# Kernel tuning notes

Measured on AMD Instinct MI355X. Metric: run time of the kernel, lower is better.

The kernel has to match this reference:

```python
"""Hybrid autoregressive decoder trunk, DEPTH layers with parallel head groups (Hymba-style).

Each layer: RMSNorm -> one combined input projection whose columns are partitioned among
  (A) differential attention (4 heads, ALiBi, causal, swept in 128-query blocks),
  (B) sliding-window GQA (window 128) with learned per-head sinks and ALiBi, banded blocks,
  (C) RWKV-7 time mixing (token shift, data-dependent decay, generalized delta-rule state),
-> per-group outputs concatenated (512 + 512 + 1024 = D_MODEL) -> one output projection -> residual add;
then RMSNorm -> SwiGLU FFN -> residual add. One final RMSNorm.
Input x: (BATCH, SEQ, D_MODEL) float32. Output: (BATCH, SEQ, D_MODEL).
"""
import math
import jax, jax.numpy as jnp
from jax import lax
import numpy as np

D_MODEL = 2048
BATCH = 1
SEQ = 8192
DEPTH = 4

DIFF_HEADS = 4
DIFF_QK_DIM = 64
DIFF_V_DIM = 2 * DIFF_QK_DIM
DIFF_WIDTH = DIFF_HEADS * DIFF_V_DIM
DIFF_QK_COLS = DIFF_HEADS * 2 * DIFF_QK_DIM
SWA_Q_HEADS = 8
SWA_KV_HEADS = 2
SWA_GROUP = SWA_Q_HEADS // SWA_KV_HEADS
SWA_HEAD_DIM = 64
SWA_WINDOW = 128
SWA_WIDTH = SWA_Q_HEADS * SWA_HEAD_DIM
SWA_KV_COLS = SWA_KV_HEADS * SWA_HEAD_DIM
RWKV_HEADS = 16
RWKV_HEAD_DIM = 64
RWKV_WIDTH = RWKV_HEADS * RWKV_HEAD_DIM
DECAY_LORA = 96
ICLR_LORA = 96
GATE_LORA = 256
RWKV_COLS = 3 * RWKV_WIDTH + DECAY_LORA + ICLR_LORA + GATE_LORA

MIX_WIDTH = DIFF_WIDTH + SWA_WIDTH + RWKV_WIDTH
IN_COLS = 2 * DIFF_QK_COLS + DIFF_WIDTH + SWA_WIDTH + 2 * SWA_KV_COLS + RWKV_COLS
FFN_HIDDEN = (8 * D_MODEL + 3 * 256 - 1) // (3 * 256) * 256

ALIBI_HEADS = DIFF_HEADS + SWA_Q_HEADS
Q_BLOCK = 128
NORM_EPS = 1e-5
RWKV_GN_EPS = 64e-5
NEG_INF = -1e30


def _split(z, sizes):
    out, start = [], 0
    for s in sizes:
        out.append(z[..., start:start + s])
        start += s
    return out


def rms_norm(x, g):
    xf = x.astype(jnp.float32)
    y = xf * lax.rsqrt(jnp.mean(xf * xf, axis=-1, keepdims=True) + NORM_EPS)
    return (y * g.astype(jnp.float32)).astype(x.dtype)


def alibi_slopes():
    idx = jnp.arange(1, ALIBI_HEADS + 1, dtype=jnp.float32)
    m = jnp.exp2(-8.0 * idx / ALIBI_HEADS)
    diff_idx = np.arange(2, ALIBI_HEADS, 3)
    swa_idx = np.setdiff1d(np.arange(ALIBI_HEADS), diff_idx)
    return m[diff_idx], m[swa_idx]


def token_shift(h, mu):
    prev = jnp.pad(h, ((0, 0), (1, 0), (0, 0)))[:, :-1]
    return h + (prev - h) * mu


def diff_attention(q, k, v, lam, lambda_init, subln_g, slopes):
    b, t = q.shape[:2]
    nblk = t // Q_BLOCK
    qf = q.astype(jnp.float32) * (DIFF_QK_DIM ** -0.5)
    kf = k.astype(jnp.float32)
    vf = v.astype(jnp.float32)
    q_blocks = jnp.moveaxis(qf.reshape(b, nblk, Q_BLOCK, DIFF_HEADS, 2, DIFF_QK_DIM), 1, 0)
    kpos = jnp.arange(t)

    def one_block(args):
        q_blk, blk = args
        s = jnp.einsum('bqhcd,bkhcd->bhcqk', q_blk, kf)
        qpos = blk * Q_BLOCK + jnp.arange(Q_BLOCK)
        dist = qpos[:, None] - kpos[None, :]
        s = s - slopes[None, :, None, None, None] * dist.astype(jnp.float32)
        s = jnp.where(dist >= 0, s, NEG_INF)
        p = jax.nn.softmax(s, axis=-1)
        w = p[:, :, 0] - lam * p[:, :, 1]
        return jnp.einsum('bhqk,bkhe->bqhe', w, vf)

    o = lax.map(one_block, (q_blocks, jnp.arange(nblk)))
    o = jnp.moveaxis(o, 0, 1).reshape(b, t, DIFF_HEADS, DIFF_V_DIM)
    o = o * lax.rsqrt(jnp.mean(o * o, axis=-1, keepdims=True) + NORM_EPS)
    o = o * subln_g.astype(jnp.float32) * (1.0 - lambda_init)
    return o.reshape(b, t, DIFF_WIDTH)


def sliding_window_attention(q, k, v, sinks, slopes):
    b, t = q.shape[:2]
    W = SWA_WINDOW
    nb = t // W
    qb = (q.astype(jnp.float32) * (SWA_HEAD_DIM ** -0.5)).reshape(
        b, nb, W, SWA_KV_HEADS, SWA_GROUP, SWA_HEAD_DIM)

    def band(z):
        zb = z.astype(jnp.float32).reshape(b, nb, W, SWA_KV_HEADS, SWA_HEAD_DIM)
        prev = jnp.pad(zb, ((0, 0), (1, 0), (0, 0), (0, 0), (0, 0)))[:, :-1]
        return jnp.concatenate([prev, zb], axis=2)

    kw, vw = band(k), band(v)
    s = jnp.einsum('bnqhgd,bnkhd->bnhgqk', qb, kw)
    i = jnp.arange(W)
    j = jnp.arange(2 * W)
    dist = i[:, None] + W - j[None, :]
    key_abs = jnp.arange(nb)[:, None, None] * W - W + j[None, None, :]
    valid = (dist >= 0) & (dist < W) & (key_abs >= 0)
    bias = -slopes.reshape(SWA_KV_HEADS, SWA_GROUP)[:, :, None, None] * dist.astype(jnp.float32)
    s = jnp.where(valid[None, :, None, None], s + bias, NEG_INF)
    sink = jnp.broadcast_to(
        sinks.astype(jnp.float32).reshape(SWA_KV_HEADS, SWA_GROUP)[None, None, :, :, None, None],
        s.shape[:-1] + (1,))
    p = jax.nn.softmax(jnp.concatenate([s, sink], axis=-1), axis=-1)[..., :-1]
    o = jnp.einsum('bnhgqk,bnkhd->bnqhgd', p, vw)
    return o.reshape(b, t, SWA_WIDTH)


def wkv7_scan(r, w, k, v, a, bvec):
    b, t, H, N = r.shape

    def step(S, inp):
        r_t, w_t, k_t, v_t, a_t, b_t = inp
        sa = jnp.einsum('bhvk,bhk->bhv', S, a_t)
        S = S * w_t[:, :, None, :] + sa[..., None] * b_t[:, :, None, :] + v_t[..., None] * k_t[:, :, None, :]
        return S, jnp.einsum('bhvk,bhk->bhv', S, r_t)

    xs = tuple(jnp.moveaxis(z, 1, 0) for z in (r, w, k, v, a, bvec))
    S0 = jnp.zeros((b, H, N, N), jnp.float32)
    _, y = lax.scan(step, S0, xs)
    return jnp.moveaxis(y, 0, 1)


def rwkv7_time_mix(feats, w0, w2, a0, a2, g2, k_k, k_a, r_k, ln_w, ln_b):
    b, t = feats.shape[:2]
    H, N = RWKV_HEADS, RWKV_HEAD_DIM
    f32 = jnp.float32
    r, k, v, wl, al, gl = _split(feats.astype(f32),
                                 [RWKV_WIDTH] * 3 + [DECAY_LORA, ICLR_LORA, GATE_LORA])
    logw = -jax.nn.softplus(-(w0.astype(f32) + jnp.tanh(wl) @ w2.astype(f32))) - 0.5
    decay = jnp.exp(-jnp.exp(logw))
    a = jax.nn.sigmoid(a0.astype(f32) + al @ a2.astype(f32))
    g = jax.nn.sigmoid(gl) @ g2.astype(f32)

    def hs(z):
        return z.reshape(b, t, H, N)

    kk = hs(k * k_k.astype(f32))
    kk = kk / jnp.maximum(jnp.sqrt(jnp.sum(kk * kk, axis=-1, keepdims=True)), 1e-12)
    k = k * (1.0 + (a - 1.0) * k_a.astype(f32))
    r4, k4, v4, a4 = hs(r), hs(k), hs(v), hs(a)
    y = wkv7_scan(r4, hs(decay), k4, v4, -kk, kk * a4)
    mu = jnp.mean(y, axis=-1, keepdims=True)
    var = jnp.mean(jnp.square(y - mu), axis=-1, keepdims=True)
    y = ((y - mu) * lax.rsqrt(var + RWKV_GN_EPS)).reshape(b, t, RWKV_WIDTH)
    y = y * ln_w.astype(f32) + ln_b.astype(f32)
    bonus = jnp.sum(r4 * k4 * r_k.astype(f32), axis=-1, keepdims=True) * v4
    y = y + bonus.reshape(b, t, RWKV_WIDTH)
    return y * g


def setup_inputs(seed: int = 0) -> dict:
    key = jax.random.key(seed)
    ks = jax.random.split(key, 22)
    f32 = jnp.float32
    L = DEPTH

    def nrm(k, shape, scale):
        return jax.random.normal(k, shape, f32) * scale

    return {
        'x': nrm(ks[0], (BATCH, SEQ, D_MODEL), 1.0),
        'attn_norm_g': 1.0 + nrm(ks[1], (L, D_MODEL), 0.02),
        'w_in': nrm(ks[2], (L, D_MODEL, IN_COLS), D_MODEL ** -0.5),
        'diff_lambda': nrm(ks[3], (L, 4, DIFF_QK_DIM), 0.1),
        'diff_subln_g': 1.0 + nrm(ks[4], (L, DIFF_V_DIM), 0.02),
        'swa_sinks': nrm(ks[5], (L, SWA_Q_HEADS), 0.5),
        'rwkv_mu': jax.random.uniform(ks[6], (L, RWKV_COLS), f32),
        'rwkv_w0': jax.random.uniform(ks[7], (L, RWKV_WIDTH), f32, minval=-5.0, maxval=0.0),
        'rwkv_w2': nrm(ks[8], (L, DECAY_LORA, RWKV_WIDTH), 0.3 * DECAY_LORA ** -0.5),
        'rwkv_a0': nrm(ks[9], (L, RWKV_WIDTH), 0.2),
        'rwkv_a2': nrm(ks[10], (L, ICLR_LORA, RWKV_WIDTH), 0.3 * ICLR_LORA ** -0.5),
        'rwkv_g2': nrm(ks[11], (L, GATE_LORA, RWKV_WIDTH), GATE_LORA ** -0.5),
        'rwkv_k_k': 0.85 + nrm(ks[12], (L, RWKV_WIDTH), 0.02),
        'rwkv_k_a': 1.0 + nrm(ks[13], (L, RWKV_WIDTH), 0.02),
        'rwkv_r_k': nrm(ks[14], (L, RWKV_HEADS, RWKV_HEAD_DIM), 0.1),
        'rwkv_ln_w': 1.0 + nrm(ks[15], (L, RWKV_WIDTH), 0.02),
        'rwkv_ln_b': nrm(ks[16], (L, RWKV_WIDTH), 0.02),
        'w_out': nrm(ks[17], (L, MIX_WIDTH, D_MODEL), MIX_WIDTH ** -0.5),
        'ffn_norm_g': 1.0 + nrm(ks[18], (L, D_MODEL), 0.02),
        'w_gate_up': nrm(ks[19], (L, D_MODEL, 2 * FFN_HIDDEN), D_MODEL ** -0.5),
        'w_down': nrm(ks[20], (L, FFN_HIDDEN, D_MODEL), FFN_HIDDEN ** -0.5),
        'final_norm_g': 1.0 + nrm(ks[21], (D_MODEL,), 0.02),
    }


def reference(x, attn_norm_g, w_in, diff_lambda, diff_subln_g, swa_sinks, rwkv_mu,
              rwkv_w0, rwkv_w2, rwkv_a0, rwkv_a2, rwkv_g2, rwkv_k_k, rwkv_k_a, rwkv_r_k,
              rwkv_ln_w, rwkv_ln_b, w_out, ffn_norm_g, w_gate_up, w_down, final_norm_g):
    b, t, _ = x.shape
    diff_slopes, swa_slopes = alibi_slopes()
    for l in range(DEPTH):
        h = rms_norm(x, attn_norm_g[l])
        proj = h @ w_in[l]
        qa, ka, va, qb, kb, vb, rw = _split(
            proj, [DIFF_QK_COLS, DIFF_QK_COLS, DIFF_WIDTH, SWA_WIDTH, SWA_KV_COLS, SWA_KV_COLS, RWKV_COLS])

        lambda_init = 0.8 - 0.6 * math.exp(-0.3 * l)
        lamv = diff_lambda[l].astype(jnp.float32)
        lam = jnp.exp(jnp.sum(lamv[0] * lamv[1])) - jnp.exp(jnp.sum(lamv[2] * lamv[3])) + lambda_init
        ya = diff_attention(qa.reshape(b, t, DIFF_HEADS, 2, DIFF_QK_DIM),
                            ka.reshape(b, t, DIFF_HEADS, 2, DIFF_QK_DIM),
                            va.reshape(b, t, DIFF_HEADS, DIFF_V_DIM),
                            lam, lambda_init, diff_subln_g[l], diff_slopes)

        yb = sliding_window_attention(qb.reshape(b, t, SWA_Q_HEADS, SWA_HEAD_DIM),
                                      kb.reshape(b, t, SWA_KV_HEADS, SWA_HEAD_DIM),
                                      vb.reshape(b, t, SWA_KV_HEADS, SWA_HEAD_DIM),
                                      swa_sinks[l], swa_slopes)

        feats = token_shift(rw, rwkv_mu[l])
        yc = rwkv7_time_mix(feats, rwkv_w0[l], rwkv_w2[l], rwkv_a0[l], rwkv_a2[l], rwkv_g2[l],
                            rwkv_k_k[l], rwkv_k_a[l], rwkv_r_k[l], rwkv_ln_w[l], rwkv_ln_b[l])

        mix = jnp.concatenate([ya.astype(x.dtype), yb.astype(x.dtype), yc.astype(x.dtype)], axis=-1)
        x = x + mix @ w_out[l]

        h = rms_norm(x, ffn_norm_g[l])
        gate, up = _split(h @ w_gate_up[l], [FFN_HIDDEN, FFN_HIDDEN])
        x = x + (jax.nn.silu(gate) * up) @ w_down[l]
    return rms_norm(x, final_norm_g)
```

## Files before the change

### kernel.hip

```cpp
#include <hip/hip_runtime.h>
#include <hip/hip_cooperative_groups.h>
#include <cstdio>
#include <cstdint>
namespace cg = cooperative_groups;

#define LAS __attribute__((address_space(3)))
typedef unsigned short bf16_t;
typedef short bf16x8 __attribute__((ext_vector_type(8)));
typedef float f32x4 __attribute__((ext_vector_type(4)));
typedef float f32x2 __attribute__((ext_vector_type(2)));
typedef float f32x16 __attribute__((ext_vector_type(16)));
typedef unsigned u32x4 __attribute__((ext_vector_type(4)));
typedef unsigned u32x2 __attribute__((ext_vector_type(2)));
typedef __bf16 bf16x2_t __attribute__((ext_vector_type(2)));

constexpr int M = 8192, DM = 2048, INC = 5824, INCP = 5888, FF = 5632, GU = 11264, RW0 = 2304, RWC = 3520;
constexpr int NL = 4, NCH = 64, CL = 128;
constexpr float EPS = 1e-5f, LOG2E = 1.4426950408889634f;
constexpr float QSC = 0.125f * LOG2E;

constexpr size_t MiB = 1u << 20;
constexpr size_t SZ_WIN = (size_t)INCP * DM * 2, SZ_WOUT = (size_t)DM * DM * 2, SZ_WGU = (size_t)GU * DM * 2, SZ_WDN = (size_t)DM * FF * 2;
constexpr size_t SZ_W2T = 1024 * 128 * 2, SZ_G2T = 1024 * 256 * 2;
constexpr size_t LW_WIN = 0, LW_WOUT = LW_WIN + SZ_WIN, LW_WGU = LW_WOUT + SZ_WOUT, LW_WDN = LW_WGU + SZ_WGU, LW_W2T = LW_WDN + SZ_WDN,
                 LW_A2T = LW_W2T + SZ_W2T, LW_G2T = LW_A2T + SZ_W2T, LW_STRIDE = LW_G2T + SZ_G2T;
constexpr size_t SZ_F = (size_t)M * 1024 * 4;
constexpr size_t WS_CTL = 0, WS_W = 1 * MiB, WS_XB = WS_W + NL * LW_STRIDE, WS_PROJ = WS_XB + (size_t)M * DM * 2,
                 WS_VAT = WS_PROJ + (size_t)M * INCP * 2, WS_VBT = WS_VAT + (size_t)512 * M * 2, WS_AW = WS_VBT + (size_t)128 * M * 2,
                 WS_AA = WS_AW + (size_t)M * 128 * 2, WS_AG = WS_AA + (size_t)M * 128 * 2, WS_R = WS_AG + (size_t)M * 256 * 2,
                 WS_KR = WS_R + SZ_F, WS_V = WS_KR + SZ_F, WS_DEC = WS_V + SZ_F, WS_A = WS_DEC + SZ_F, WS_G = WS_A + SZ_F,
                 WS_KF = WS_G + SZ_F, WS_AN = WS_KF + SZ_F, WS_BB = WS_AN + SZ_F, WS_PB = WS_BB + SZ_F, WS_UB = WS_PB + SZ_F,
                 WS_SI = WS_UB + SZ_F, WS_OD = WS_SI + SZ_F, WS_ML = WS_OD + 4 * SZ_F, WS_KNP = WS_ML + (size_t)4 * M * 16 * 4, WS_MIX = WS_KNP + 65536, WS_SSQA = WS_MIX + (size_t)M * DM * 2,
                 WS_SSQB = WS_SSQA + (size_t)M * 32 * 4, WS_END = WS_SSQB + (size_t)M * 32 * 4;
constexpr size_t WS_H = WS_PROJ;
static_assert((size_t)M * FF * 2 <= (size_t)M * INCP * 2, "H overlay");

constexpr int LDS_BYTES = 147456;

struct Params { const float* in[22]; float* out; unsigned char* ws; };
typedef const __attribute__((address_space(4))) Params* KP;
__device__ __forceinline__ KP fresh_params() { KP k = (KP)__builtin_amdgcn_kernarg_segment_ptr(); asm volatile("" : "+s"(k)); return k; }

__device__ __forceinline__ unsigned cvtpk(float lo, float hi) { f32x2 v = {lo, hi}; bf16x2_t b = __builtin_convertvector(v, bf16x2_t); return __builtin_bit_cast(unsigned, b); }
__device__ __forceinline__ float bf2f(unsigned short b) { return __builtin_bit_cast(float, (unsigned)b << 16); }
__device__ __forceinline__ float bflo(unsigned w) { return __builtin_bit_cast(float, w << 16); }
__device__ __forceinline__ float bfhi(unsigned w) { return __builtin_bit_cast(float, w & 0xffff0000u); }
template <int CTRL> __device__ __forceinline__ float dppm(float v) { return __builtin_bit_cast(float, __builtin_amdgcn_mov_dpp(__builtin_bit_cast(int, v), CTRL, 0xF, 0xF, true)); }
__device__ __forceinline__ float xor16_sum(float v) { const unsigned b = __builtin_bit_cast(unsigned, v); auto rr = __builtin_amdgcn_permlane16_swap(b, b, false, false); return __builtin_bit_cast(float, (unsigned)rr[0]) + __builtin_bit_cast(float, (unsigned)rr[1]); }
__device__ __forceinline__ float xor32_sum(float v) { const unsigned b = __builtin_bit_cast(unsigned, v); auto rr = __builtin_amdgcn_permlane32_swap(b, b, false, false); return __builtin_bit_cast(float, (unsigned)rr[0]) + __builtin_bit_cast(float, (unsigned)rr[1]); }
__device__ __forceinline__ float xor32_max(float v) { const unsigned b = __builtin_bit_cast(unsigned, v); auto rr = __builtin_amdgcn_permlane32_swap(b, b, false, false); return fmaxf(__builtin_bit_cast(float, (unsigned)rr[0]), __builtin_bit_cast(float, (unsigned)rr[1])); }
__device__ __forceinline__ float row16_sum(float v) { v += dppm<0xB1>(v); v += dppm<0x4E>(v); v += dppm<0x141>(v); v += dppm<0x140>(v); return v; }
__device__ __forceinline__ float wave_sum(float v) { return xor32_sum(xor16_sum(row16_sum(v))); }
__device__ __forceinline__ float dpp_xor1(float v) { return __builtin_bit_cast(float, __builtin_amdgcn_mov_dpp(__builtin_bit_cast(int, v), 0xB1, 0xF, 0xF, true)); }
__device__ __forceinline__ float dpp_xor2(float v) { return __builtin_bit_cast(float, __builtin_amdgcn_mov_dpp(__builtin_bit_cast(int, v), 0x4E, 0xF, 0xF, true)); }
__device__ __forceinline__ float quad_sum(float v) { v += dpp_xor1(v); v += dpp_xor2(v); return v; }
__device__ __forceinline__ float sigmoidf_(float x) { return 1.0f / (1.0f + __expf(-x)); }

__device__ __forceinline__ int fresh_tid(int wave0) { unsigned z = 0u; asm volatile("" : "+v"(z)); int t = wave0 * 64 + (int)__builtin_amdgcn_mbcnt_hi(~0u, __builtin_amdgcn_mbcnt_lo(~0u, z)); asm volatile("" : "+v"(t)); return t; }

__device__ __forceinline__ float row_rstd(const float* ssq, int row, int fq) {
    const float* pp = ssq + (size_t)row * 32 + 8 * fq; const f32x4 a = *(const f32x4*)pp, b = *(const f32x4*)(pp + 4);
    float s = ((a[0] + a[1]) + (a[2] + a[3])) + ((b[0] + b[1]) + (b[2] + b[3]));
    s = xor32_sum(xor16_sum(s));
    return rsqrtf(s * (1.0f / DM) + EPS);
}

namespace pg8 {
constexpr int BM = 256, BK = 64, HALF = 128, HTB = HALF * BK * 2, STAGE_BYTES = 8 * HTB, NXCD = 8, WGM = 8;
__host__ __device__ __forceinline__ int lds_byte(int r, int c) { const int st = (r >> 4) * 2 + (c >> 5), rr = r & 15, cc = c & 31, ob = rr * 64 + cc * 2; return st * 1024 + (ob ^ (((ob >> 9) & 1) << 5)); }
__host__ __device__ __forceinline__ void stage_rc(int b, int& R, int& C) { const int st = b / 1024, sb = b % 1024, swz = sb ^ (((sb >> 9) & 1) << 5); R = (st >> 1) * 16 + swz / 64; C = (st & 1) * 32 + (swz % 64) / 2; }
__host__ __device__ __forceinline__ int perm32(int rho) { const int n = rho >> 4, i = rho & 15; return 8 * (i >> 2) + 4 * n + (i & 3); }
struct Unit { int pm, pn; };
struct Gemm { const bf16_t* A; const bf16_t* Bt; int M, N, K; };
struct StaticOrder {
    int nM, nN, nwg, G, c;
    __host__ __device__ void init(int M_, int N_, int G_, int c_) { nM = M_ / BM; nN = N_ / BM; nwg = nM * nN; G = G_; c = c_; }
    __host__ __device__ bool next(int i, Unit& u) const {
        const long L = (long)i * G + c; if (L >= nwg) return false;
        int wgid = (int)L; { const int q = nwg / NXCD, r = nwg % NXCD, xcd = wgid % NXCD, off = wgid / NXCD; wgid = (xcd < r ? xcd * (q + 1) : r * (q + 1) + (xcd - r) * q) + off; }
        const int nig = WGM * nN, gid = wgid / nig, fm = gid * WGM, gsz = (nM - fm) < WGM ? (nM - fm) : WGM;
        u.pm = fm + ((wgid % nig) % gsz); u.pn = (wgid % nig) / gsz; return true;
    }
};

template <class Epi, class Sched, bool ALIGN_EPI, bool SP2>
__device__ __forceinline__ void gemm_phase(LAS unsigned char* lds, const Gemm g, const Sched& S, const Epi& E, const int tid) {
    const int wid = __builtin_amdgcn_readfirstlane(tid >> 6), lane = tid & 63, wr = wid >> 2, wc = wid & 3, fr = lane & 15, fq = lane >> 4;
    const int K = g.K, nt = K / BK;
    unsigned voffA[2], voffB[2];
#pragma unroll
    for (int i = 0; i < 2; ++i) { int R, C; stage_rc(tid * 16 + i * 8192, R, C); const int Rb = Epi::PERM ? ((R & ~31) + perm32(R & 31)) : R;
        voffA[i] = (unsigned)(R * K + C) * 2u; voffB[i] = (unsigned)(Rb * K + C) * 2u; }
    const size_t kstep = (size_t)(BK * 2);
    const size_t hstep = (size_t)HALF * K * 2;
    const size_t tstep = 2 * hstep;
    const unsigned ldsw = (unsigned)wid * 1024u;
    const int aoff = lds_byte(wr * 64 + fr, fq * 8), boff = lds_byte(wc * 32 + fr, fq * 8);
#define PG8_SA(b, h) (((b) * 2 + (h)) * HTB)
#define PG8_SB(b, h) ((4 + (b) * 2 + (h)) * HTB)
#define PG8_STAGE(bufoff, gbase, voff) do { _Pragma("unroll") for (int _i = 0; _i < 2; ++_i) \
        __builtin_amdgcn_global_load_lds((const unsigned*)((const char*)(gbase) + (voff)[_i]), (LAS unsigned*)(lds + (bufoff) + ldsw + _i * 8192), 16, 0, 0); } while (0)
#define PG8_LDA(dst, b, h) do { _Pragma("unroll") for (int m = 0; m < 4; ++m) _Pragma("unroll") for (int k = 0; k < 2; ++k) dst[m][k] = *(const LAS bf16x8*)(lds + PG8_SA(b, h) + aoff + m * 2048 + k * 1024); } while (0)
#define PG8_LDB(dst, b, h) do { _Pragma("unroll") for (int n = 0; n < 2; ++n) _Pragma("unroll") for (int k = 0; k < 2; ++k) dst[n][k] = *(const LAS bf16x8*)(lds + PG8_SB(b, h) + boff + n * 2048 + k * 1024); } while (0)
#define PG8_MMA(ai, bj, At, Bt) do { __builtin_amdgcn_s_setprio(1); _Pragma("unroll") for (int m = 0; m < 4; ++m) _Pragma("unroll") for (int n = 0; n < 2; ++n) _Pragma("unroll") for (int k = 0; k < 2; ++k) \
        acc[ai][bj][m][n] = __builtin_amdgcn_mfma_f32_16x16x32_bf16(Bt[n][k], At[m][k], acc[ai][bj][m][n], 0, 0, 0); __builtin_amdgcn_s_setprio(0); } while (0)
#define PG8_WAIT_V(n) asm volatile("s_waitcnt vmcnt(" #n ")" ::: "memory")
#define PG8_WAIT_L(n) asm volatile("s_waitcnt lgkmcnt(" #n ")" ::: "memory")
#define PG8_BAR __builtin_amdgcn_s_barrier()
#define PG8_SCHED __builtin_amdgcn_sched_barrier(0)
// ... 67 lines not shown
#pragma unroll
            for (int b = 0; b < 2; ++b)
#pragma unroll
                for (int m = 0; m < 4; ++m)
#pragma unroll
                    for (int n = 0; n < 2; ++n) acc[a][b][m][n] = (f32x4){0.f, 0.f, 0.f, 0.f};
        cur = nxt; cA = nA; cB = nB; ++ui;
        if constexpr (ALIGN_EPI) { if (wr == 1) PG8_BAR; }
    }
    PG8_WAIT_V(0);
    if constexpr (!ALIGN_EPI) { if (wr == 0) PG8_BAR; }
    PG8_BAR;
#undef PG8_SA
#undef PG8_SB
#undef PG8_STAGE
#undef PG8_LDA
#undef PG8_LDB
#undef PG8_MMA
#undef PG8_WAIT_V
#undef PG8_WAIT_L
#undef PG8_BAR
#undef PG8_SCHED
}

struct EpiProj {
    static constexpr bool PERM = true;
    bf16_t* O; int ldc; const float* ssq;
    __device__ __forceinline__ void operator()(const f32x4 (&acc)[2][2][4][2], const Unit& u, int wr, int wc, int fr, int fq) const {
        const int row0 = u.pm * BM + wr * 64 + fr, col0 = u.pn * BM + wc * 32 + 8 * fq;
#pragma unroll
        for (int ai = 0; ai < 2; ++ai)
#pragma unroll
            for (int m = 0; m < 4; ++m) { const int row = row0 + ai * HALF + m * 16; const float rs = row_rstd(ssq, row, fq);
                bf16_t* rowp = O + (size_t)row * ldc + col0;
#pragma unroll
                for (int bj = 0; bj < 2; ++bj) { const f32x4 v0 = acc[ai][bj][m][0] * rs, v1 = acc[ai][bj][m][1] * rs;
                    u32x4 w; w.x = cvtpk(v0[0], v0[1]); w.y = cvtpk(v0[2], v0[3]); w.z = cvtpk(v1[0], v1[1]); w.w = cvtpk(v1[2], v1[3]);
                    *(u32x4*)(rowp + bj * HALF) = w; } }
    }
};
struct EpiSwiGLU {
    static constexpr bool PERM = true;
    bf16_t* O; const float* ssq;
    __device__ __forceinline__ void operator()(const f32x4 (&acc)[2][2][4][2], const Unit& u, int wr, int wc, int fr, int fq) const {
        const int row0 = u.pm * BM + wr * 64 + fr, col0 = u.pn * HALF + wc * 32 + 8 * fq;
#pragma unroll
        for (int ai = 0; ai < 2; ++ai)
#pragma unroll
            for (int m = 0; m < 4; ++m) { const int row = row0 + ai * HALF + m * 16; const float rs = row_rstd(ssq, row, fq);
                float h[8];
#pragma unroll
                for (int n = 0; n < 2; ++n)
#pragma unroll
                    for (int j = 0; j < 4; ++j) { const float gt = acc[ai][0][m][n][j] * rs, up = acc[ai][1][m][n][j] * rs; h[n * 4 + j] = gt * up / (1.0f + __expf(-gt)); }
                u32x4 w; w.x = cvtpk(h[0], h[1]); w.y = cvtpk(h[2], h[3]); w.z = cvtpk(h[4], h[5]); w.w = cvtpk(h[6], h[7]);
                *(u32x4*)(O + (size_t)row * FF + col0) = w; }
    }
};
struct EpiResid {
    static constexpr bool PERM = false;
    float* X; bf16_t* XB; float* ssq;
    __device__ __forceinline__ void operator()(const f32x4 (&acc)[2][2][4][2], const Unit& u, int wr, int wc, int fr, int fq) const {
        const int row0 = u.pm * BM + wr * 64 + fr, col0 = u.pn * BM + wc * 32 + 4 * fq;
#pragma unroll
        for (int ai = 0; ai < 2; ++ai)
#pragma unroll
            for (int m = 0; m < 4; ++m) { const int row = row0 + ai * HALF + m * 16; const size_t off = (size_t)row * DM + col0; float ss = 0.f;
#pragma unroll
                for (int bj = 0; bj < 2; ++bj)
#pragma unroll
                    for (int n = 0; n < 2; ++n) { const size_t o = off + bj * HALF + n * 16; const f32x4 xv = *(const f32x4*)(X + o) + acc[ai][bj][m][n];
                        *(f32x4*)(X + o) = xv; u32x2 w; w.x = cvtpk(xv[0], xv[1]); w.y = cvtpk(xv[2], xv[3]); *(u32x2*)(XB + o) = w;
                        ss += (xv[0] * xv[0] + xv[1] * xv[1]) + (xv[2] * xv[2] + xv[3] * xv[3]); }
                ss = xor32_sum(xor16_sum(ss));
                if (fq == 0) ssq[(size_t)row * 32 + u.pn * 4 + wc] = ss; }
    }
};
template <int MODE> struct EpiLora {
    static constexpr bool PERM = false;
    float* O; const float* bias;
    __device__ __forceinline__ void operator()(const f32x4 (&acc)[2][2][4][2], const Unit& u, int wr, int wc, int fr, int fq) const {
        const int row0 = u.pm * BM + wr * 64 + fr, col0 = u.pn * BM + wc * 32 + 4 * fq;
#pragma unroll
        for (int bj = 0; bj < 2; ++bj)
#pragma unroll
            for (int n = 0; n < 2; ++n) { const int col = col0 + bj * HALF + n * 16;
                f32x4 bv = (f32x4){0.f, 0.f, 0.f, 0.f}; if (MODE != 2) bv = *(const f32x4*)(bias + col);
#pragma unroll
                for (int ai = 0; ai < 2; ++ai)
#pragma unroll
                    for (int m = 0; m < 4; ++m) { const int row = row0 + ai * HALF + m * 16; f32x4 v = acc[ai][bj][m][n] + bv;
                        if (MODE == 0) {
#pragma unroll
                            for (int j = 0; j < 4; ++j) { const float z = -v[j]; const float sp = fmaxf(z, 0.f) + log1pf(__expf(-fabsf(z))); v[j] = __expf(-__expf(-sp - 0.5f)); }
                        } else if (MODE == 1) {
#pragma unroll
                            for (int j = 0; j < 4; ++j) v[j] = sigmoidf_(v[j]);
                        }
                        *(f32x4*)(O + (size_t)row * 1024 + col) = v; } }
    }
};
}

template <int MAP>
__device__ __forceinline__ void transpose_item(const float* W, int K, int N, bf16_t* WT, const float* gk, LAS float* scr, int item, int lane) {
    const int nblk = N / 32, kb = item / nblk, nb = item % nblk, k0 = 64 * kb, n0 = 32 * nb;
    float v[32];
    const float* wp = W + (size_t)(k0 + (lane >> 5)) * N + n0 + (lane & 31);
#pragma unroll
    for (int i = 0; i < 32; ++i) v[i] = __builtin_nontemporal_load(wp + (size_t)(2 * i) * N);
    const int c = lane & 7;
    f32x4 g0 = (f32x4){1.f, 1.f, 1.f, 1.f}, g1 = g0;
    if (gk) { g0 = *(const f32x4*)(gk + k0 + 8 * c); g1 = *(const f32x4*)(gk + k0 + 8 * c + 4); }
#pragma unroll
    for (int i = 0; i < 32; ++i) scr[(2 * i + (lane >> 5)) * 33 + (lane & 31)] = v[i];
    asm volatile("s_waitcnt lgkmcnt(0)" ::: "memory");
#pragma unroll
    for (int j = 0; j < 4; ++j) { const int n = n0 + (lane >> 3) + 8 * j; const LAS float* s = scr + (8 * c) * 33 + (n - n0);
        float sc = 1.f; int drow = n;
        if (MAP == 0) { if (n < 512 || (n >= 1536 && n < 2048)) sc = QSC; }
        if (MAP == 1) { const int hn = n < FF ? n : n - FF; drow = (hn >> 7) * 256 + (n < FF ? 0 : 128) + (hn & 127); }
        const f32x4 h0 = g0 * sc, h1 = g1 * sc;
        u32x4 o; o.x = cvtpk(s[0 * 33] * h0[0], s[1 * 33] * h0[1]); o.y = cvtpk(s[2 * 33] * h0[2], s[3 * 33] * h0[3]); o.z = cvtpk(s[4 * 33] * h1[0], s[5 * 33] * h1[1]); o.w = cvtpk(s[6 * 33] * h1[2], s[7 * 33] * h1[3]);
        *(u32x4*)(WT + (size_t)drow * K + k0 + 8 * c) = o; }
    asm volatile("s_waitcnt lgkmcnt(0)" ::: "memory");
}

constexpr int I_IN = (DM / 64) * (INC / 32), I_OUT = (DM / 64) * (DM / 32), I_GU = (DM / 64) * (GU / 32), I_DN = (FF / 64) * (DM / 32);
constexpr int CONV_ITEMS = I_IN + I_OUT + I_GU + I_DN;
__device__ __forceinline__ void convert_item(KP p, int l, int r, LAS float* scr, int lane) {
    unsigned char* wb = p->ws + WS_W + (size_t)l * LW_STRIDE;
    if (r < I_IN) { transpose_item<0>(p->in[2] + (size_t)l * DM * INC, DM, INC, (bf16_t*)(wb + LW_WIN), p->in[1] + l * DM, scr, r, lane); return; } r -= I_IN;
    if (r < I_OUT) { transpose_item<2>(p->in[17] + (size_t)l * DM * DM, DM, DM, (bf16_t*)(wb + LW_WOUT), nullptr, scr, r, lane); return; } r -= I_OUT;
    if (r < I_GU) { transpose_item<1>(p->in[19] + (size_t)l * DM * GU, DM, GU, (bf16_t*)(wb + LW_WGU), p->in[18] + l * DM, scr, r, lane); return; } r -= I_GU;
    transpose_item<2>(p->in[20] + (size_t)l * FF * DM, FF, DM, (bf16_t*)(wb + LW_WDN), nullptr, scr, r, lane);
}

__device__ __forceinline__ void phase0(KP p, LAS unsigned char* lds, int gw, int NGW, int wave, int lane) {
    LAS float* scr = (LAS float*)(lds + wave * 16384);
    for (int it = gw; it < CONV_ITEMS; it += NGW) convert_item(p, 0, it, scr, lane);
    const int gt = gw * 64 + lane, NGT = NGW * 64;
    for (int l = 0; l < NL; ++l) {
        unsigned char* wb = p->ws + WS_W + (size_t)l * LW_STRIDE;
        bf16_t* w2t = (bf16_t*)(wb + LW_W2T); bf16_t* a2t = (bf16_t*)(wb + LW_A2T); bf16_t* g2t = (bf16_t*)(wb + LW_G2T);
        const float* w2 = p->in[8] + (size_t)l * 96 * 1024; const float* a2 = p->in[10] + (size_t)l * 96 * 1024; const float* g2 = p->in[11] + (size_t)l * 256 * 1024;
        for (int i = gt; i < 1024 * 128; i += NGT) { const int n = i >> 7, k = i & 127;
            w2t[i] = (bf16_t)(cvtpk(k < 96 ? w2[k * 1024 + n] : 0.f, 0.f) & 0xffff); a2t[i] = (bf16_t)(cvtpk(k < 96 ? a2[k * 1024 + n] : 0.f, 0.f) & 0xffff); }
// ... 58 lines not shown
    }
    {   LAS float* kr = (LAS float*)(lds + 8 * 8448);
        if ((lane & 7) == 0) kr[wave * 8 + (lane >> 3)] = knmax;
        __syncthreads();
        if (wave == 0 && lane < 8) { float m = kr[lane];
#pragma unroll
            for (int w2 = 1; w2 < 8; ++w2) m = fmaxf(m, kr[w2 * 8 + lane]);
            ((float*)(p->ws + WS_KNP))[(size_t)(gw >> 3) * 8 + lane] = m; }
        __syncthreads(); }
}

__device__ __forceinline__ void phase_prep2(KP p, int l, int gw, int NGW, int lane) {
    const float* KR = (const float*)(p->ws + WS_KR); const float* A = (const float*)(p->ws + WS_A);
    float* KF = (float*)(p->ws + WS_KF); float* AN = (float*)(p->ws + WS_AN); float* BB = (float*)(p->ws + WS_BB);
    const float* k_k = p->in[12] + l * 1024; const float* k_a = p->in[13] + l * 1024;
    const int c0 = 16 * lane;
    for (int t = gw; t < M; t += NGW) { const size_t o = (size_t)t * 1024 + c0; float n2 = 0.f; f32x4 kkv[4], kr[4], av[4];
#pragma unroll
        for (int q = 0; q < 4; ++q) { kr[q] = *(const f32x4*)(KR + o + 4 * q); av[q] = *(const f32x4*)(A + o + 4 * q); kkv[q] = kr[q] * *(const f32x4*)(k_k + c0 + 4 * q);
            n2 += (kkv[q][0] * kkv[q][0] + kkv[q][1] * kkv[q][1]) + (kkv[q][2] * kkv[q][2] + kkv[q][3] * kkv[q][3]); }
        n2 = quad_sum(n2); const float inv = 1.0f / fmaxf(sqrtf(n2), 1e-12f);
#pragma unroll
        for (int q = 0; q < 4; ++q) { const f32x4 kk = kkv[q] * inv; const f32x4 ka = *(const f32x4*)(k_a + c0 + 4 * q);
            *(f32x4*)(KF + o + 4 * q) = kr[q] * (1.0f + (av[q] - 1.0f) * ka); *(f32x4*)(AN + o + 4 * q) = -kk; *(f32x4*)(BB + o + 4 * q) = kk * av[q]; }
    }
}

template <int MODE>
__device__ __forceinline__ void scan_task(KP p, int l, LAS unsigned char* wl, int c, int h, int lane) {
    constexpr int NPV = MODE == 0 ? 1 : (MODE == 1 ? 2 : 3);
    constexpr int SB = 4;
    LAS float* vec = (LAS float*)wl;
    LAS float* ybuf = (LAS float*)(wl + 7 * SB * 256);
    const float* DECp = (const float*)(p->ws + WS_DEC); const float* Ap = (const float*)(p->ws + WS_A); const bf16_t* PROJ = (const bf16_t*)(p->ws + WS_PROJ);
    const int rb = lane >> 2, cb = lane & 3, t0 = c * CL;
    f32x2 s[4][8];
    if (MODE == 0) {
#pragma unroll
        for (int r = 0; r < 4; ++r)
#pragma unroll
            for (int q = 0; q < 8; ++q) { s[r][q].x = (4 * rb + r == 16 * cb + 2 * q) ? 1.f : 0.f; s[r][q].y = (4 * rb + r == 16 * cb + 2 * q + 1) ? 1.f : 0.f; }
    } else if (MODE == 1) {
#pragma unroll
        for (int r = 0; r < 4; ++r)
#pragma unroll
            for (int q = 0; q < 8; ++q) s[r][q] = (f32x2){0.f, 0.f};
    } else {
        const float* SI = (const float*)(p->ws + WS_SI) + ((size_t)(h * NCH + c)) * 4096;
#pragma unroll
        for (int x = 0; x < 16; ++x) { const f32x4 v = *(const f32x4*)(SI + (16 * cb + x) * 64 + 4 * rb);
#pragma unroll
            for (int r = 0; r < 4; ++r) { if (x & 1) s[r][x >> 1].y = v[r]; else s[r][x >> 1].x = v[r]; } }
    }
    float lnw = 0.f, lnb = 0.f, rk = 0.f;
    if (MODE == 2) { lnw = p->in[15][l * 1024 + 64 * h + lane]; lnb = p->in[16][l * 1024 + 64 * h + lane]; rk = p->in[14][l * 1024 + 64 * h + lane]; }
    const int lst = lane >> 4, lq = lane & 15;
    const f32x4 kk4 = *(const f32x4*)(p->in[12] + l * 1024 + 64 * h + 4 * lq), ka4 = *(const f32x4*)(p->in[13] + l * 1024 + 64 * h + 4 * lq);
    const size_t goff = (size_t)(t0 + lst) * 1024 + 64 * h + 4 * lq;
    const int pvo[3] = {1024, 2048, 0};
    f32x4 mu4[NPV];
#pragma unroll
    for (int v = 0; v < NPV; ++v) mu4[v] = *(const f32x4*)(p->in[6] + (size_t)l * RWC + pvo[v] + 64 * h + 4 * lq);
    const bf16_t* pj = PROJ + (size_t)(t0 + lst) * INCP + RW0 + 64 * h + 4 * lq;
    const float* Gp = (const float*)(p->ws + WS_G);
    struct Pre { f32x4 dec, a, g; u32x2 cur[NPV], prv[NPV]; };
    Pre pA, pB;
#define SCAN_LOAD(P_, SBI) do { if ((SBI) < CL / SB) { const size_t ro = (size_t)(SB * (SBI)); P_.dec = *(const f32x4*)(DECp + goff + ro * 1024); P_.a = *(const f32x4*)(Ap + goff + ro * 1024); \
        if constexpr (MODE == 2) P_.g = *(const f32x4*)(Gp + goff + ro * 1024); \
        const bool first = (t0 + (int)ro + lst) == 0; \
        _Pragma("unroll") for (int v = 0; v < NPV; ++v) { P_.cur[v] = *(const u32x2*)(pj + ro * INCP + pvo[v]); P_.prv[v] = first ? (u32x2){0u, 0u} : *(const u32x2*)(pj + ro * INCP + pvo[v] - INCP); } } } while (0)
#define SCAN_SHIFT(P_, V) ({ const f32x4 c_ = (f32x4){bflo(P_.cur[V].x), bfhi(P_.cur[V].x), bflo(P_.cur[V].y), bfhi(P_.cur[V].y)}, q_ = (f32x4){bflo(P_.prv[V].x), bfhi(P_.prv[V].x), bflo(P_.prv[V].y), bfhi(P_.prv[V].y)}; c_ + (q_ - c_) * mu4[V]; })
#define SCAN_STAGE(P_) do { const f32x4 kr = SCAN_SHIFT(P_, 0), av = P_.a; const f32x4 kkv = kr * kk4; \
        float n2 = (kkv[0] * kkv[0] + kkv[1] * kkv[1]) + (kkv[2] * kkv[2] + kkv[3] * kkv[3]); n2 = row16_sum(n2); \
        const float inv = 1.0f / fmaxf(sqrtf(n2), 1e-12f); const f32x4 kkn = kkv * inv; \
        LAS float* vw = vec + lst * 64 + 4 * lq; \
        *(LAS f32x4*)(vw + 0 * SB * 64) = P_.dec; *(LAS f32x4*)(vw + 1 * SB * 64) = -kkn; *(LAS f32x4*)(vw + 2 * SB * 64) = kkn * av; \
        if constexpr (MODE != 0) { *(LAS f32x4*)(vw + 3 * SB * 64) = kr * (1.0f + (av - 1.0f) * ka4); *(LAS f32x4*)(vw + 4 * SB * 64) = SCAN_SHIFT(P_, 1); } \
        if constexpr (MODE == 2) { *(LAS f32x4*)(vw + 5 * SB * 64) = SCAN_SHIFT(P_, 2); *(LAS f32x4*)(vw + 6 * SB * 64) = P_.g; } } while (0)
    SCAN_LOAD(pA, 0); SCAN_LOAD(pB, 1);
    for (int sb = 0; sb < CL / SB; ++sb) {
        if (sb & 1) { SCAN_STAGE(pB); SCAN_LOAD(pB, sb + 2); } else { SCAN_STAGE(pA); SCAN_LOAD(pA, sb + 2); }
#pragma unroll 1
        for (int st = 0; st < SB; ++st) {
            const LAS float* vb = vec + st * 64 + 16 * cb;
            float sa[4];
            {   f32x2 a2[8];
#pragma unroll
                for (int q = 0; q < 4; ++q) { const f32x4 y = *(const LAS f32x4*)(vb + 1 * SB * 64 + 4 * q); a2[2 * q] = (f32x2){y[0], y[1]}; a2[2 * q + 1] = (f32x2){y[2], y[3]}; }
#pragma unroll
                for (int r = 0; r < 4; ++r) { f32x2 a = s[r][0] * a2[0];
#pragma unroll
                    for (int q = 1; q < 8; ++q) a = s[r][q] * a2[q] + a;
                    sa[r] = quad_sum(a.x + a.y); } }
            f32x4 vv = (f32x4){0.f, 0.f, 0.f, 0.f};
            if (MODE != 0) vv = *(const LAS f32x4*)(vec + (4 * SB + st) * 64 + 4 * rb);
#pragma unroll
            for (int q = 0; q < 4; ++q) { const f32x4 w4 = *(const LAS f32x4*)(vb + 0 * SB * 64 + 4 * q), b4 = *(const LAS f32x4*)(vb + 2 * SB * 64 + 4 * q);
                const f32x2 w0 = (f32x2){w4[0], w4[1]}, w1 = (f32x2){w4[2], w4[3]}, b0 = (f32x2){b4[0], b4[1]}, b1 = (f32x2){b4[2], b4[3]};
                if (MODE == 0) {
#pragma unroll
                    for (int r = 0; r < 4; ++r) { s[r][2 * q] = s[r][2 * q] * w0 + b0 * sa[r]; s[r][2 * q + 1] = s[r][2 * q + 1] * w1 + b1 * sa[r]; }
                } else { const f32x4 k4 = *(const LAS f32x4*)(vb + 3 * SB * 64 + 4 * q); const f32x2 k0 = (f32x2){k4[0], k4[1]}, k1 = (f32x2){k4[2], k4[3]};
#pragma unroll
                    for (int r = 0; r < 4; ++r) { s[r][2 * q] = s[r][2 * q] * w0 + (b0 * sa[r] + k0 * vv[r]); s[r][2 * q + 1] = s[r][2 * q + 1] * w1 + (b1 * sa[r] + k1 * vv[r]); }
                } }
            if (MODE == 2) {
                f32x2 r2[8];
#pragma unroll
                for (int q = 0; q < 4; ++q) { const f32x4 x = *(const LAS f32x4*)(vb + 5 * SB * 64 + 4 * q); r2[2 * q] = (f32x2){x[0], x[1]}; r2[2 * q + 1] = (f32x2){x[2], x[3]}; }
                f32x4 yv;
#pragma unroll
                for (int r = 0; r < 4; ++r) { f32x2 a = s[r][0] * r2[0];
#pragma unroll
                    for (int q = 1; q < 8; ++q) a = s[r][q] * r2[q] + a;
                    yv[r] = quad_sum(a.x + a.y); }
                if (cb == 0) *(LAS f32x4*)(ybuf + st * 64 + 4 * rb) = yv;
            }
        }
        if (MODE == 2) {
            bf16_t* MIX = (bf16_t*)(p->ws + WS_MIX);
#pragma unroll 1
            for (int st = 0; st < SB; ++st) { const int t = t0 + SB * sb + st;
                const float y = ybuf[st * 64 + lane]; const float rr = vec[(5 * SB + st) * 64 + lane], kk = vec[(3 * SB + st) * 64 + lane], vv = vec[(4 * SB + st) * 64 + lane];
                const float mean = wave_sum(y) * (1.0f / 64.0f); const float d = y - mean; const float var = wave_sum(d * d) * (1.0f / 64.0f);
                const float bon = wave_sum(rr * kk * rk);
                const float g = vec[(6 * SB + st) * 64 + lane];
                const float o = (d * rsqrtf(var + 64e-5f) * lnw + lnb + bon * vv) * g;
                MIX[(size_t)t * DM + 1024 + 64 * h + lane] = (bf16_t)(cvtpk(o, 0.f) & 0xffff); }
        }
    }
    if (MODE == 0) { float* dst = (float*)(p->ws + WS_PB) + ((size_t)(h * NCH + c)) * 4096;
#pragma unroll
        for (int r = 0; r < 4; ++r)
#pragma unroll
            for (int q = 0; q < 4; ++q) *(f32x4*)(dst + (4 * rb + r) * 64 + 16 * cb + 4 * q) = (f32x4){s[r][2 * q].x, s[r][2 * q].y, s[r][2 * q + 1].x, s[r][2 * q + 1].y}; }
    if (MODE == 1) { float* dst = (float*)(p->ws + WS_UB) + ((size_t)(h * NCH + c)) * 4096;
#pragma unroll
        for (int x = 0; x < 16; ++x) { f32x4 v;
#pragma unroll
            for (int r = 0; r < 4; ++r) v[r] = (x & 1) ? s[r][x >> 1].y : s[r][x >> 1].x;
            *(f32x4*)(dst + (16 * cb + x) * 64 + 4 * rb) = v; } }
}

#undef SCAN_LOAD
#undef SCAN_SHIFT
#undef SCAN_STAGE
__device__ __forceinline__ void s2_head(KP p, LAS unsigned char* lds, int h, const int tid) {
    const float* PB = (const float*)(p->ws + WS_PB) + (size_t)h * NCH * 4096; const float* UT = (const float*)(p->ws + WS_UB) + (size_t)h * NCH * 4096;
    float* SI = (float*)(p->ws + WS_SI) + (size_t)h * NCH * 4096;
    const int lane = tid & 63, w = __builtin_amdgcn_readfirstlane(tid >> 6), n = lane & 31, lh = lane >> 5, to = (w >> 1) & 1, ti = w & 1;
    static_assert((NCH - 1) % 3 == 0, "three rotating prefetch buffers");
    if (w >= 4) {
        for (int c = 0; c < NCH - 1; ++c) __syncthreads();
    } else {
        f32x16 sreg, ua, ub, uc2; float pa[32], pb[32], pc2[32];
#pragma unroll
        for (int r = 0; r < 16; ++r) sreg[r] = 0.f;
        const int offu = (32 * to + 4 * lh) * 64 + 32 * ti + n, offp = (4 * lh) * 64 + 32 * to + n;
#define S2_LOAD(CH, U_, P_) do { const int ch_ = (CH) < NCH - 1 ? (CH) : NCH - 2; const float* pb_ = PB + (size_t)ch_ * 4096 + offp; const float* ub_ = UT + (size_t)ch_ * 4096 + offu; \
        _Pragma("unroll") for (int r = 0; r < 16; ++r) { const int cr = ((r & 3) + 8 * (r >> 2)) * 64; U_[r] = ub_[cr]; P_[r] = pb_[cr]; P_[16 + r] = pb_[2048 + cr]; } } while (0)
#define S2_STEP(C, UC_, PC_, UN_, PN_) do { \
        {   float* si = SI + (size_t)(C) * 4096 + offu; \
            _Pragma("unroll") for (int r = 0; r < 16; ++r) si[((r & 3) + 8 * (r >> 2)) * 64] = sreg[r]; } \
        LAS f32x4* ex = (LAS f32x4*)(lds + ((C) & 1) * 16384); \
        _Pragma("unroll") for (int q = 0; q < 4; ++q) ex[(w * 4 + q) * 64 + lane] = (f32x4){sreg[4 * q], sreg[4 * q + 1], sreg[4 * q + 2], sreg[4 * q + 3]}; \
        __syncthreads(); \
        S2_LOAD((C) + 2, UN_, PN_); \
        f32x16 preg; \
        _Pragma("unroll") for (int q = 0; q < 4; ++q) { const f32x4 v = ex[((w ^ 2) * 4 + q) * 64 + lane]; preg[4 * q] = v[0]; preg[4 * q + 1] = v[1]; preg[4 * q + 2] = v[2]; preg[4 * q + 3] = v[3]; } \
        f32x16 acc = UC_; \
        if (to == 0) { \
            _Pragma("unroll") for (int r = 0; r < 16; ++r) acc = __builtin_amdgcn_mfma_f32_32x32x2f32(PC_[r], sreg[r], acc, 0, 0, 0); \
            _Pragma("unroll") for (int r = 0; r < 16; ++r) acc = __builtin_amdgcn_mfma_f32_32x32x2f32(PC_[16 + r], preg[r], acc, 0, 0, 0); \
        } else { \
            _Pragma("unroll") for (int r = 0; r < 16; ++r) acc = __builtin_amdgcn_mfma_f32_32x32x2f32(PC_[r], preg[r], acc, 0, 0, 0); \
            _Pragma("unroll") for (int r = 0; r < 16; ++r) acc = __builtin_amdgcn_mfma_f32_32x32x2f32(PC_[16 + r], sreg[r], acc, 0, 0, 0); } \
        sreg = acc; } while (0)
        S2_LOAD(0, ua, pa); S2_LOAD(1, ub, pb);
#pragma unroll 1
        for (int c = 0; c < NCH - 1; c += 3) {
            S2_STEP(c, ua, pa, uc2, pc2);
// ... 183 lines not shown
        const unsigned x = xb_xcc_id();
        __builtin_amdgcn_s_waitcnt(0);
        unsigned nloc = st[0], nx = st[1];
        if (nloc == 0u) { xcd_barrier_complete(bar, x, nloc, nx); st[0] = nloc; st[1] = nx; }
        const unsigned old = xb_add(&bar[XB_XSUB(x)], 1u);
        const unsigned gen = old / nloc;
        if (old + 1u == (gen + 1u) * nloc) {
            __builtin_amdgcn_fence(__ATOMIC_RELEASE, "agent");
            asm volatile("s_waitcnt vmcnt(0)" ::: "memory");
            const unsigned og = xb_add(&bar[XB_TOP], 1u);
            const unsigned tg = og / nx;
            if (og + 1u == (tg + 1u) * nx) xb_add(&bar[XB_TOPGEN], 1u);
            else XB_SPIN(xb_ld(&bar[XB_TOPGEN]) == tg, bar);
            __builtin_amdgcn_fence(__ATOMIC_ACQUIRE, "agent");
            xb_add(&bar[XB_XGEN(x)], 1u);
            asm volatile("s_waitcnt vmcnt(0)" ::: "memory");
        } else {
            XB_SPIN(xb_ld(&bar[XB_XGEN(x)]) == gen, bar);
            __builtin_amdgcn_fence(__ATOMIC_ACQUIRE, "agent");
            asm volatile("s_waitcnt vmcnt(0)" ::: "memory");
        }
    }
    __syncthreads();
}

#ifndef DUPBAR
#define DUPBAR 1
#endif
#define GSYNC() do { FRESH(); for (int rb_ = 0; rb_ < DUPBAR; ++rb_) xcd_barrier((unsigned*)(p->ws + WS_CTL) + 4096, (volatile LAS unsigned*)(lds + LDS_BYTES - 32), tid); } while (0)
#define PTRS() unsigned* ctl = (unsigned*)(p->ws + WS_CTL); bf16_t* XB = (bf16_t*)(p->ws + WS_XB); bf16_t* PROJ = (bf16_t*)(p->ws + WS_PROJ); bf16_t* MIX = (bf16_t*)(p->ws + WS_MIX); bf16_t* H = (bf16_t*)(p->ws + WS_H); \
    float* ssqA = (float*)(p->ws + WS_SSQA); float* ssqB = (float*)(p->ws + WS_SSQB); unsigned char* wb = p->ws + WS_W + (size_t)l * LW_STRIDE; (void)ctl; (void)XB; (void)PROJ; (void)MIX; (void)H; (void)ssqA; (void)ssqB; (void)wb
#define FRESH() KP p = fresh_params(); int G = gridDim.x, bx = blockIdx.x; asm volatile("" : "+s"(G), "+s"(bx)); const int NGW = G * 8; (void)NGW; const int tid = fresh_tid(wave0), lane = tid & 63, wave = __builtin_amdgcn_readfirstlane(tid >> 6), gw = bx * 8 + wave; (void)lane; (void)gw
template <int L> __device__ __forceinline__ void layer_body(LAS unsigned char* lds, const int wave0) {
    constexpr int l = L;

#ifndef DUP1
#define DUP1 1
#endif
        for (int rep = 0; rep < DUP1; ++rep) {   if (rep) GSYNC(); FRESH(); PTRS(); pg8::Gemm g{XB, (const bf16_t*)(wb + LW_WIN), M, INCP, DM}; pg8::StaticOrder S; S.init(M, INCP, G, bx);
            pg8::EpiProj E{PROJ, INCP, ssqA};
            pg8::gemm_phase<pg8::EpiProj, pg8::StaticOrder, true, true>(lds, g, S, E, tid); }
        GSYNC();
#ifndef DUP234
#define DUP234 1
#endif
        for (int rep = 0; rep < DUP234; ++rep) { if (rep) GSYNC(); FRESH(); phase_prep1(p, l, lds, gw, NGW, wave, lane); }
        GSYNC();
        {   FRESH(); PTRS(); pg8::Gemm g{(const bf16_t*)(p->ws + WS_AW), (const bf16_t*)(wb + LW_W2T), M, 1024, 128}; pg8::StaticOrder S; S.init(M, 1024, G, bx);
            pg8::EpiLora<0> E{(float*)(p->ws + WS_DEC), p->in[7] + l * 1024};
            pg8::gemm_phase<pg8::EpiLora<0>, pg8::StaticOrder, true, true>(lds, g, S, E, tid); }
        {   FRESH(); PTRS(); pg8::Gemm g{(const bf16_t*)(p->ws + WS_AA), (const bf16_t*)(wb + LW_A2T), M, 1024, 128}; pg8::StaticOrder S; S.init(M, 1024, G, (bx + 128) % G);
            pg8::EpiLora<1> E{(float*)(p->ws + WS_A), p->in[9] + l * 1024};
            pg8::gemm_phase<pg8::EpiLora<1>, pg8::StaticOrder, true, true>(lds, g, S, E, tid); }
        {   FRESH(); PTRS(); pg8::Gemm g{(const bf16_t*)(p->ws + WS_AG), (const bf16_t*)(wb + LW_G2T), M, 1024, 256}; pg8::StaticOrder S; S.init(M, 1024, G, bx);
            pg8::EpiLora<2> E{(float*)(p->ws + WS_G), nullptr};
            pg8::gemm_phase<pg8::EpiLora<2>, pg8::StaticOrder, true, true>(lds, g, S, E, tid); }
        GSYNC();
        {   FRESH(); LAS unsigned char* wl = lds + wave * 14336;
#ifndef DUP57
#define DUP57 1
#endif
            for (int rep = 0; rep < DUP57; ++rep) for (int it = gw; it < 2 * NCH * 16; it += NGW) { const int mode = it & 1, ch = it >> 1, c = ch % NCH, h = ch / NCH;
                if (mode == 0) scan_task<0>(p, l, wl, c, h, lane); else scan_task<1>(p, l, wl, c, h, lane); } }
        GSYNC();
#ifndef DUP6
#define DUP6 1
#endif
        for (int rep = 0; rep < DUP6; ++rep) {   if (rep) GSYNC(); FRESH(); PTRS(); LAS int* slot = (LAS int*)(lds + LDS_BYTES - 64);
            LAS float* knl = (LAS float*)(lds + LDS_BYTES - 128);
            {   LAS float* kr = (LAS float*)lds; const float* knp = (const float*)(p->ws + WS_KNP); const int g = tid & 7, part = tid >> 3; float m = 0.f;
                for (int b2 = part; b2 < G; b2 += 64) m = fmaxf(m, knp[(size_t)b2 * 8 + g]);
                kr[part * 8 + g] = m; __syncthreads();
                if (tid < 8) { float mm = kr[tid]; for (int q2 = 1; q2 < 64; ++q2) mm = fmaxf(mm, kr[q2 * 8 + tid]); knl[tid] = mm; }
                __syncthreads(); }
            const float* sinks = p->in[5] + l * 8;
            for (;;) {
                if (tid == 0) *slot = (int)atomicAdd(ctl + 64 * (l + 1) + 16 * rep, 1u);
                __syncthreads();
                const int it = *slot;
                __syncthreads();
                if (it >= 656) break;
                if (it < 16) {
#ifndef NO_S2
                    s2_head(p, lds, it, tid);
#endif
                }
                else if (it < 656) { const int d = it - 16, h = 3 - d / 160, u = d % 160, c = u & 1, v = u >> 1; int qb, seg;
                    if (v < 32) { qb = 31 - (v >> 2); seg = v & 3; } else if (v < 56) { const int w2 = v - 32; qb = 23 - w2 / 3; seg = w2 % 3; }
                    else if (v < 72) { const int w2 = v - 56; qb = 15 - (w2 >> 1); seg = w2 & 1; } else { qb = 79 - v; seg = 0; }
                    const float slope2 = exp2f(-2.0f * (float)(h + 1)) * LOG2E;
                    const float kn = sqrtf(knl[h * 2 + c]);
                    const int kt1 = 4 * qb + 3, klo = 32 * seg, khi = (klo + 31 < kt1) ? klo + 31 : kt1;
                    attn_unit<128, false>(lds, PROJ + h * 128 + c * 64, PROJ + 512 + h * 128 + c * 64, (const bf16_t*)(p->ws + WS_VAT) + (size_t)(h * 128) * M, slope2, qb * 256, 0.f,
                                          (float*)(p->ws + WS_OD) + (size_t)seg * M * 1024 + h * 256 + c * 128, (float*)(p->ws + WS_ML) + (size_t)seg * M * 16 + h * 4 + c * 2, nullptr, tid, klo, khi, kn); }
            } }
        GSYNC();
        {   FRESH(); LAS unsigned char* wl = lds + wave * 14336;
            for (int rep = 0; rep < DUP57; ++rep) for (int it = gw; it < NCH * 16; it += NGW) { const int c = it % NCH, h = it / NCH; scan_task<2>(p, l, wl, c, h, lane); }
            phase_diffcombine(p, l, gw, NGW, lane);
            __syncthreads();
            {   PTRS(); LAS int* slot = (LAS int*)(lds + LDS_BYTES - 64); const float* sinks = p->in[5] + l * 8;
                constexpr int NCONV = (l + 1 < NL) ? (CONV_ITEMS + 7) / 8 : 0;
                for (;;) {
                    if (tid == 0) *slot = 656 + (int)atomicAdd(ctl + 64 * (l + 1) + 32, 1u);
                    __syncthreads();
                    const int it = *slot;
                    __syncthreads();
// ... 69 lines not shown
```

Measured before the change: 5.660 ms.

## Use fast reciprocal/rsqrt intrinsics and vectorize RWKV group-norm output epilogue

Replaces IEEE divisions and sqrt in sigmoid, SwiGLU, k-normalization and the decay softplus with hardware rcp/rsq/log approximations. It also rewrites the MODE 2 scan output so four lanes groups handle four timesteps at once with 16-lane DPP reductions and packed bf16x4 stores, instead of a serial per-timestep loop with full-wave reductions. Finally it staggers the start unit of the gate LoRA GEMM like the preceding one. Approximate intrinsics slightly change numerics.

```diff
diff --git a/kernel.hip b/kernel.hip
--- a/kernel.hip
+++ b/kernel.hip
@@ -54,7 +54,7 @@
 __device__ __forceinline__ float dpp_xor1(float v) { return __builtin_bit_cast(float, __builtin_amdgcn_mov_dpp(__builtin_bit_cast(int, v), 0xB1, 0xF, 0xF, true)); }
 __device__ __forceinline__ float dpp_xor2(float v) { return __builtin_bit_cast(float, __builtin_amdgcn_mov_dpp(__builtin_bit_cast(int, v), 0x4E, 0xF, 0xF, true)); }
 __device__ __forceinline__ float quad_sum(float v) { v += dpp_xor1(v); v += dpp_xor2(v); return v; }
-__device__ __forceinline__ float sigmoidf_(float x) { return 1.0f / (1.0f + __expf(-x)); }
+__device__ __forceinline__ float sigmoidf_(float x) { return __builtin_amdgcn_rcpf(1.0f + __expf(-x)); }
 
 __device__ __forceinline__ int fresh_tid(int wave0) { unsigned z = 0u; asm volatile("" : "+v"(z)); int t = wave0 * 64 + (int)__builtin_amdgcn_mbcnt_hi(~0u, __builtin_amdgcn_mbcnt_lo(~0u, z)); asm volatile("" : "+v"(t)); return t; }
 
@@ -228,7 +228,7 @@
 #pragma unroll
                 for (int n = 0; n < 2; ++n)
 #pragma unroll
-                    for (int j = 0; j < 4; ++j) { const float gt = acc[ai][0][m][n][j] * rs, up = acc[ai][1][m][n][j] * rs; h[n * 4 + j] = gt * up / (1.0f + __expf(-gt)); }
+                    for (int j = 0; j < 4; ++j) { const float gt = acc[ai][0][m][n][j] * rs, up = acc[ai][1][m][n][j] * rs; h[n * 4 + j] = gt * up * __builtin_amdgcn_rcpf(1.0f + __expf(-gt)); }
                 u32x4 w; w.x = cvtpk(h[0], h[1]); w.y = cvtpk(h[2], h[3]); w.z = cvtpk(h[4], h[5]); w.w = cvtpk(h[6], h[7]);
                 *(u32x4*)(O + (size_t)row * FF + col0) = w; }
     }
@@ -268,7 +268,7 @@
                     for (int m = 0; m < 4; ++m) { const int row = row0 + ai * HALF + m * 16; f32x4 v = acc[ai][bj][m][n] + bv;
                         if (MODE == 0) {
 #pragma unroll
-                            for (int j = 0; j < 4; ++j) { const float z = -v[j]; const float sp = fmaxf(z, 0.f) + log1pf(__expf(-fabsf(z))); v[j] = __expf(-__expf(-sp - 0.5f)); }
+                            for (int j = 0; j < 4; ++j) { const float z = -v[j]; const float sp = fmaxf(z, 0.f) + __logf(1.0f + __expf(-fabsf(z))); v[j] = __expf(-__expf(-sp - 0.5f)); }
                         } else if (MODE == 1) {
 #pragma unroll
                             for (int j = 0; j < 4; ++j) v[j] = sigmoidf_(v[j]);
@@ -433,10 +433,10 @@
 #pragma unroll
             for (int r = 0; r < 4; ++r) { if (x & 1) s[r][x >> 1].y = v[r]; else s[r][x >> 1].x = v[r]; } }
     }
-    float lnw = 0.f, lnb = 0.f, rk = 0.f;
-    if (MODE == 2) { lnw = p->in[15][l * 1024 + 64 * h + lane]; lnb = p->in[16][l * 1024 + 64 * h + lane]; rk = p->in[14][l * 1024 + 64 * h + lane]; }
     const int lst = lane >> 4, lq = lane & 15;
     const f32x4 kk4 = *(const f32x4*)(p->in[12] + l * 1024 + 64 * h + 4 * lq), ka4 = *(const f32x4*)(p->in[13] + l * 1024 + 64 * h + 4 * lq);
+    f32x4 lnw4 = (f32x4){0.f, 0.f, 0.f, 0.f}, lnb4 = lnw4, rk4 = lnw4;
+    if (MODE == 2) { lnw4 = *(const f32x4*)(p->in[15] + l * 1024 + 64 * h + 4 * lq); lnb4 = *(const f32x4*)(p->in[16] + l * 1024 + 64 * h + 4 * lq); rk4 = *(const f32x4*)(p->in[14] + l * 1024 + 64 * h + 4 * lq); }
     const size_t goff = (size_t)(t0 + lst) * 1024 + 64 * h + 4 * lq;
     const int pvo[3] = {1024, 2048, 0};
     f32x4 mu4[NPV];
@@ -453,7 +453,7 @@
 #define SCAN_SHIFT(P_, V) ({ const f32x4 c_ = (f32x4){bflo(P_.cur[V].x), bfhi(P_.cur[V].x), bflo(P_.cur[V].y), bfhi(P_.cur[V].y)}, q_ = (f32x4){bflo(P_.prv[V].x), bfhi(P_.prv[V].x), bflo(P_.prv[V].y), bfhi(P_.prv[V].y)}; c_ + (q_ - c_) * mu4[V]; })
 #define SCAN_STAGE(P_) do { const f32x4 kr = SCAN_SHIFT(P_, 0), av = P_.a; const f32x4 kkv = kr * kk4; \
         float n2 = (kkv[0] * kkv[0] + kkv[1] * kkv[1]) + (kkv[2] * kkv[2] + kkv[3] * kkv[3]); n2 = row16_sum(n2); \
-        const float inv = 1.0f / fmaxf(sqrtf(n2), 1e-12f); const f32x4 kkn = kkv * inv; \
+        const float inv = __builtin_amdgcn_rsqf(fmaxf(n2, 1e-24f)); const f32x4 kkn = kkv * inv; \
         LAS float* vw = vec + lst * 64 + 4 * lq; \
         *(LAS f32x4*)(vw + 0 * SB * 64) = P_.dec; *(LAS f32x4*)(vw + 1 * SB * 64) = -kkn; *(LAS f32x4*)(vw + 2 * SB * 64) = kkn * av; \
         if constexpr (MODE != 0) { *(LAS f32x4*)(vw + 3 * SB * 64) = kr * (1.0f + (av - 1.0f) * ka4); *(LAS f32x4*)(vw + 4 * SB * 64) = SCAN_SHIFT(P_, 1); } \
@@ -500,14 +500,17 @@
         }
         if (MODE == 2) {
             bf16_t* MIX = (bf16_t*)(p->ws + WS_MIX);
-#pragma unroll 1
-            for (int st = 0; st < SB; ++st) { const int t = t0 + SB * sb + st;
-                const float y = ybuf[st * 64 + lane]; const float rr = vec[(5 * SB + st) * 64 + lane], kk = vec[(3 * SB + st) * 64 + lane], vv = vec[(4 * SB + st) * 64 + lane];
-                const float mean = wave_sum(y) * (1.0f / 64.0f); const float d = y - mean; const float var = wave_sum(d * d) * (1.0f / 64.0f);
-                const float bon = wave_sum(rr * kk * rk);
-                const float g = vec[(6 * SB + st) * 64 + lane];
-                const float o = (d * rsqrtf(var + 64e-5f) * lnw + lnb + bon * vv) * g;
-                MIX[(size_t)t * DM + 1024 + 64 * h + lane] = (bf16_t)(cvtpk(o, 0.f) & 0xffff); }
+            const int t = t0 + SB * sb + lst; const LAS float* vr = vec + lst * 64 + 4 * lq;
+            const f32x4 y = *(const LAS f32x4*)(ybuf + lst * 64 + 4 * lq), rr = *(const LAS f32x4*)(vr + 5 * SB * 64), kk = *(const LAS f32x4*)(vr + 3 * SB * 64),
+                        vv = *(const LAS f32x4*)(vr + 4 * SB * 64), g = *(const LAS f32x4*)(vr + 6 * SB * 64);
+            const float mean = row16_sum((y[0] + y[1]) + (y[2] + y[3])) * (1.0f / 64.0f);
+            const f32x4 d = y - mean;
+            const float var = row16_sum((d[0] * d[0] + d[1] * d[1]) + (d[2] * d[2] + d[3] * d[3])) * (1.0f / 64.0f);
+            const f32x4 rkk = rr * kk * rk4;
+            const float bon = row16_sum((rkk[0] + rkk[1]) + (rkk[2] + rkk[3]));
+            const f32x4 o = (d * __builtin_amdgcn_rsqf(var + 64e-5f) * lnw4 + lnb4 + vv * bon) * g;
+            u32x2 wv; wv.x = cvtpk(o[0], o[1]); wv.y = cvtpk(o[2], o[3]);
+            *(u32x2*)(MIX + (size_t)t * DM + 1024 + 64 * h + 4 * lq) = wv;
         }
     }
     if (MODE == 0) { float* dst = (float*)(p->ws + WS_PB) + ((size_t)(h * NCH + c)) * 4096;
@@ -797,7 +800,7 @@
         {   FRESH(); PTRS(); pg8::Gemm g{(const bf16_t*)(p->ws + WS_AA), (const bf16_t*)(wb + LW_A2T), M, 1024, 128}; pg8::StaticOrder S; S.init(M, 1024, G, (bx + 128) % G);
             pg8::EpiLora<1> E{(float*)(p->ws + WS_A), p->in[9] + l * 1024};
             pg8::gemm_phase<pg8::EpiLora<1>, pg8::StaticOrder, true, true>(lds, g, S, E, tid); }
-        {   FRESH(); PTRS(); pg8::Gemm g{(const bf16_t*)(p->ws + WS_AG), (const bf16_t*)(wb + LW_G2T), M, 1024, 256}; pg8::StaticOrder S; S.init(M, 1024, G, bx);
+        {   FRESH(); PTRS(); pg8::Gemm g{(const bf16_t*)(p->ws + WS_AG), (const bf16_t*)(wb + LW_G2T), M, 1024, 256}; pg8::StaticOrder S; S.init(M, 1024, G, (bx + 128) % G);
             pg8::EpiLora<2> E{(float*)(p->ws + WS_G), nullptr};
             pg8::gemm_phase<pg8::EpiLora<2>, pg8::StaticOrder, true, true>(lds, g, S, E, tid); }
         GSYNC();
```

Result: faster. 5.343 ms (-5.6%).
